# Performance work log

Measured on AMD Instinct MI355X. Metric: run time of the kernel, lower is better.

Reference implementation:

```python
import math
import jax, jax.numpy as jnp
from jax import lax
import numpy as np

D_MODEL = 4096
BATCH = 4
SEQ = 2048
DEPTH = 1
DEC_BATCH = 128
DEC_SEQ = 4

D_MIX = 2 * D_MODEL
D_M = D_MIX // 2
D_S = D_MIX - D_M
M_HEADS = 8
M_HEAD_IN = D_M // M_HEADS
M_V_DIM = D_M // M_HEADS
M_QK_DIM = M_V_DIM // 2
S_HEAD_DIM = 64
S_HEADS = D_S // S_HEAD_DIM
S_STATE = 128
S_GROUPS = 8
S_HPG = S_HEADS // S_GROUPS
CONV_DIM = D_S + 2 * S_GROUPS * S_STATE
CONV_K = 4
CHUNK = 64
PLE_DIM = 256
GATE_CAP = 15.0
EPS = 1e-6
IN_SIZES = (D_M, D_M, D_M, D_M, M_HEADS, M_HEADS, D_S, CONV_DIM, S_HEADS)
IN_COLS = 4 * D_M + 2 * M_HEADS + D_S + CONV_DIM + S_HEADS


def _rmsnorm(x, g):
    xf = x.astype(jnp.float32)
    y = xf * lax.rsqrt(jnp.mean(xf * xf, axis=-1, keepdims=True) + EPS)
    return (y * g.astype(jnp.float32)).astype(x.dtype)


def _softcap(x):
    return GATE_CAP * jnp.tanh(x / GATE_CAP)


def _causal_conv(u, buf, w, b):
    L = u.shape[1]
    full = jnp.concatenate([buf.astype(u.dtype), u], axis=1)
    y = b
    for j in range(CONV_K):
        y = y + full[:, j:j + L] * w[j]
    return y, full[:, full.shape[1] - (CONV_K - 1):]


def _to_chunks(t, nc, c):
    return jnp.moveaxis(t.reshape(t.shape[0], nc, c, *t.shape[2:]), 1, 0)


def _mlstm(q, k, v, ig, lf, C0, n0, m0):
    bsz, L = q.shape[:2]
    c = math.gcd(L, CHUNK)
    nc = L // c
    causal = jnp.tril(jnp.ones((c, c), dtype=bool))

    def step(carry, inp):
        C, n, m = carry
        qc, kc, vc, igc, lfc = inp
        b = jnp.cumsum(lfc, axis=1)
        dmat = jnp.where(causal[None, :, :, None],
                         b[:, :, None, :] - b[:, None, :, :] + igc[:, None, :, :], -jnp.inf)
        inter = b + m[:, None, :]
        m_t = jnp.maximum(inter, jnp.max(dmat, axis=2))
        w = jnp.exp(dmat - m_t[:, :, None, :])
        a_inter = jnp.exp(inter - m_t)
        s = jnp.einsum('bthd,bshd->btsh', qc, kc) * w
        num = jnp.einsum('btsh,bshv->bthv', s, vc) + a_inter[..., None] * jnp.einsum('bthd,bhdv->bthv', qc, C)
        den = jnp.sum(s, axis=2) + a_inter * jnp.einsum('bthd,bhd->bth', qc, n)
        h = num / jnp.maximum(jnp.abs(den), jnp.exp(-m_t))[..., None]
        b_end = b[:, -1]
        lw = b_end[:, None, :] - b + igc
        m_new = jnp.maximum(b_end + m, jnp.max(lw, axis=1))
        wk = jnp.exp(lw - m_new[:, None, :])
        decay = jnp.exp(b_end + m - m_new)
        C_new = decay[..., None, None] * C + jnp.einsum('bsh,bshd,bshv->bhdv', wk, kc, vc)
        n_new = decay[..., None] * n + jnp.einsum('bsh,bshd->bhd', wk, kc)
        return (C_new, n_new, m_new), h

    f32 = jnp.float32
    xs = tuple(_to_chunks(t.astype(f32), nc, c) for t in (q, k, v, ig, lf))
    (C, n, m), h = lax.scan(step, (C0.astype(f32), n0.astype(f32), m0.astype(f32)), xs)
    return jnp.moveaxis(h, 0, 1).reshape(bsz, L, M_HEADS, M_V_DIM), C, n, m


def _ssd(x, dt, la, bm, cm, h0):
    bsz, L = x.shape[:2]
    c = math.gcd(L, CHUNK)
    nc = L // c
    causal = jnp.tril(jnp.ones((c, c), dtype=bool))

    def step(h, inp):
        xc, dtc, lac, bc, cc = inp
        a = jnp.cumsum(lac, axis=1)
        decay = jnp.exp(jnp.where(causal[None, :, :, None, None], a[:, :, None] - a[:, None], -jnp.inf))
        xdt = xc * dtc[..., None]
        cb = jnp.einsum('btgn,bsgn->btsg', cc, bc)
        y = (jnp.einsum('btsg,btsgr,bsgrp->btgrp', cb, decay, xdt)
             + jnp.exp(a)[..., None] * jnp.einsum('btgn,bgrpn->btgrp', cc, h))
        a_end = a[:, -1]
        h_new = (jnp.exp(a_end)[..., None, None] * h
                 + jnp.einsum('bsgr,bsgrp,bsgn->bgrpn', jnp.exp(a_end[:, None] - a), xdt, bc))
        return h_new, y

    f32 = jnp.float32
    xs = tuple(_to_chunks(t.astype(f32), nc, c) for t in (x, dt, la, bm, cm))
    h, y = lax.scan(step, h0.astype(f32), xs)
    return jnp.moveaxis(y, 0, 1).reshape(bsz, L, S_GROUPS, S_HPG, S_HEAD_DIM), h


def _layer(x, p, m_conv0, m_C0, m_n0, m_m0, s_conv0, s_h0, w):
    (norm_in, w_in, b_ig, b_fg, m_conv_w, m_conv_b, w_q, w_k, m_norm,
     s_conv_w, s_conv_b, dt_bias, a_log, d_skip, s_norm, w_out, ple_proj, ple_gate, ple_norm) = w
    bsz, L, _ = x.shape
    f32 = jnp.float32
    xn = _rmsnorm(x, norm_in)
    proj = xn @ w_in
    u_m, v_m, o_m, z_m, ig, fg, z_s, xbc, dt = jnp.split(proj, np.cumsum(IN_SIZES)[:-1].tolist(), axis=-1)

    uc, m_conv1 = _causal_conv(u_m, m_conv0, m_conv_w, m_conv_b)
    uc = jax.nn.silu(uc).reshape(bsz, L, M_HEADS, M_HEAD_IN)
    q = jnp.einsum('blhe,hed->blhd', uc, w_q)
    k = jnp.einsum('blhe,hed->blhd', uc, w_k) * (M_QK_DIM ** -0.5)
    v = v_m.reshape(bsz, L, M_HEADS, M_V_DIM)
    ig = _softcap(ig.astype(f32) + b_ig)
    lf = jax.nn.log_sigmoid(_softcap(fg.astype(f32) + b_fg))
    hm, m_C1, m_n1, m_m1 = _mlstm(q, k, v, ig, lf, m_C0, m_n0, m_m0)
    hm = jax.nn.sigmoid(o_m.astype(f32)).reshape(bsz, L, M_HEADS, M_V_DIM) * hm
    hm = _rmsnorm(hm, m_norm.reshape(M_HEADS, M_V_DIM)).reshape(bsz, L, D_M).astype(x.dtype)
    hm = hm * jax.nn.silu(z_m)

    xc, s_conv1 = _causal_conv(xbc, s_conv0, s_conv_w, s_conv_b)
    xc = jax.nn.silu(xc)
    xs, bm, cm = jnp.split(xc, [D_S, D_S + S_GROUPS * S_STATE], axis=-1)
    xs = xs.reshape(bsz, L, S_GROUPS, S_HPG, S_HEAD_DIM).astype(f32)
    bm = bm.reshape(bsz, L, S_GROUPS, S_STATE)
    cm = cm.reshape(bsz, L, S_GROUPS, S_STATE)
    dt = jax.nn.softplus(dt.astype(f32) + dt_bias).reshape(bsz, L, S_GROUPS, S_HPG)
    a = -jnp.exp(a_log.astype(f32)).reshape(S_GROUPS, S_HPG)
    ys, s_h1 = _ssd(xs, dt, dt * a, bm, cm, s_h0.reshape(bsz, S_GROUPS, S_HPG, S_HEAD_DIM, S_STATE))
    ys = ys + d_skip.astype(f32).reshape(S_GROUPS, S_HPG, 1) * xs
    ys = ys.reshape(bsz, L, D_S).astype(x.dtype) * jax.nn.silu(z_s)
    ys = _rmsnorm(ys.reshape(bsz, L, S_GROUPS, D_S // S_GROUPS),
                  s_norm.reshape(S_GROUPS, D_S // S_GROUPS)).reshape(bsz, L, D_S)

    x = x + jnp.concatenate([hm, ys], axis=-1) @ w_out
    gate = jax.nn.sigmoid(_rmsnorm(x, ple_norm) @ ple_gate)
    x = x + gate * (p.astype(x.dtype) @ ple_proj)
    return x, (m_C1, m_n1, m_m1, m_conv1, s_h1.reshape(bsz, S_HEADS, S_HEAD_DIM, S_STATE), s_conv1)


def setup_inputs(seed: int = 0) -> dict:
    key = jax.random.key(seed)
    ks = jax.random.split(key, 32)
    nrm = jax.random.normal
    f32 = jnp.float32
    dt0 = jnp.exp(jax.random.uniform(ks[20], (DEPTH, S_HEADS), f32, math.log(1e-3), math.log(1e-1)))
    return {
        "x_prompt": nrm(ks[0], (BATCH, SEQ, D_MODEL), f32),
        "x_sample": nrm(ks[1], (DEC_BATCH, DEC_SEQ, D_MODEL), f32),
        "p_prompt": nrm(ks[2], (DEPTH, BATCH, SEQ, PLE_DIM), f32),
        "p_sample": nrm(ks[3], (DEPTH, DEC_BATCH, DEC_SEQ, PLE_DIM), f32),
        "state_m_C": 0.05 * nrm(ks[4], (DEPTH, DEC_BATCH, M_HEADS, M_QK_DIM, M_V_DIM), f32),
        "state_m_n": 0.05 * nrm(ks[5], (DEPTH, DEC_BATCH, M_HEADS, M_QK_DIM), f32),
        "state_m_m": nrm(ks[6], (DEPTH, DEC_BATCH, M_HEADS), f32),
        "state_m_conv": nrm(ks[7], (DEPTH, DEC_BATCH, CONV_K - 1, D_M), f32),
        "state_s_ssm": 0.1 * nrm(ks[8], (DEPTH, DEC_BATCH, S_HEADS, S_HEAD_DIM, S_STATE), f32),
        "state_s_conv": nrm(ks[9], (DEPTH, DEC_BATCH, CONV_K - 1, CONV_DIM), f32),
        "norm_in": 1.0 + 0.02 * nrm(ks[10], (DEPTH, D_MODEL), f32),
        "w_in": nrm(ks[11], (DEPTH, D_MODEL, IN_COLS), f32) * D_MODEL ** -0.5,
        "b_ig": -1.0 + 0.5 * nrm(ks[12], (DEPTH, M_HEADS), f32),
        "b_fg": 3.0 + 0.5 * nrm(ks[13], (DEPTH, M_HEADS), f32),
        "m_conv_w": 0.5 * nrm(ks[14], (DEPTH, CONV_K, D_M), f32),
        "m_conv_b": 0.02 * nrm(ks[15], (DEPTH, D_M), f32),
        "w_q": nrm(ks[16], (DEPTH, M_HEADS, M_HEAD_IN, M_QK_DIM), f32) * M_HEAD_IN ** -0.5,
        "w_k": nrm(ks[17], (DEPTH, M_HEADS, M_HEAD_IN, M_QK_DIM), f32) * M_HEAD_IN ** -0.5,
        "m_norm": 1.0 + 0.02 * nrm(ks[18], (DEPTH, D_M), f32),
        "s_conv_w": 0.5 * nrm(ks[19], (DEPTH, CONV_K, CONV_DIM), f32),
        "s_conv_b": 0.02 * nrm(ks[21], (DEPTH, CONV_DIM), f32),
        "dt_bias": dt0 + jnp.log(-jnp.expm1(-dt0)),
        "a_log": jnp.log(jax.random.uniform(ks[22], (DEPTH, S_HEADS), f32, 1.0, 16.0)),
        "d_skip": 1.0 + 0.1 * nrm(ks[23], (DEPTH, S_HEADS), f32),
        "s_norm": 1.0 + 0.02 * nrm(ks[24], (DEPTH, D_S), f32),
        "w_out": nrm(ks[25], (DEPTH, D_MIX, D_MODEL), f32) * D_MIX ** -0.5,
        "ple_proj": nrm(ks[26], (DEPTH, PLE_DIM, D_MODEL), f32) * PLE_DIM ** -0.5,
        "ple_gate": nrm(ks[27], (DEPTH, D_MODEL, D_MODEL), f32) * D_MODEL ** -0.5,
        "ple_norm": 1.0 + 0.02 * nrm(ks[28], (DEPTH, D_MODEL), f32),
        "final_norm": 1.0 + 0.02 * nrm(ks[29], (D_MODEL,), f32),
    }


def reference(x_prompt, x_sample, p_prompt, p_sample, state_m_C, state_m_n, state_m_m, state_m_conv,
              state_s_ssm, state_s_conv, norm_in, w_in, b_ig, b_fg, m_conv_w, m_conv_b, w_q, w_k, m_norm,
              s_conv_w, s_conv_b, dt_bias, a_log, d_skip, s_norm, w_out, ple_proj, ple_gate, ple_norm,
              final_norm):
    f32 = jnp.float32
    bp = x_prompt.shape[0]
    yp, ysm = x_prompt, x_sample
    new_p = [[] for _ in range(6)]
    new_s = [[] for _ in range(6)]
    for i in range(DEPTH):
        w = (norm_in[i], w_in[i], b_ig[i], b_fg[i], m_conv_w[i], m_conv_b[i], w_q[i], w_k[i], m_norm[i],
             s_conv_w[i], s_conv_b[i], dt_bias[i], a_log[i], d_skip[i], s_norm[i], w_out[i],
             ple_proj[i], ple_gate[i], ple_norm[i])
        yp, sp = _layer(yp, p_prompt[i],
                        jnp.zeros((bp, CONV_K - 1, D_M), x_prompt.dtype),
                        jnp.zeros((bp, M_HEADS, M_QK_DIM, M_V_DIM), f32),
                        jnp.zeros((bp, M_HEADS, M_QK_DIM), f32),
                        jnp.full((bp, M_HEADS), -jnp.inf, f32),
                        jnp.zeros((bp, CONV_K - 1, CONV_DIM), x_prompt.dtype),
                        jnp.zeros((bp, S_HEADS, S_HEAD_DIM, S_STATE), f32), w)
        ysm, ss = _layer(ysm, p_sample[i], state_m_conv[i], state_m_C[i], state_m_n[i], state_m_m[i],
                         state_s_conv[i], state_s_ssm[i], w)
        for lst, st in zip(new_p, sp):
            lst.append(st)
        for lst, st in zip(new_s, ss):
            lst.append(st)
    y_prompt = _rmsnorm(yp, final_norm)
    y_sample = _rmsnorm(ysm, final_norm)
    p_C, p_n, p_m, p_mconv, p_ssm, p_sconv = (jnp.stack(l) for l in new_p)
# ... rest of the reference not shown
```

## Files before the change

### kernel.hip

```cpp
#include <hip/hip_runtime.h>
#include <cstdio>

#ifndef PROBE_DUP
#define PROBE_DUP -1
#endif
#ifndef PG8_SP2
#define PG8_SP2 true
#endif
#ifndef MK_N_LAUNCHES
#define MK_N_LAUNCHES 1
#endif

#define GAS __attribute__((address_space(1)))
#define LAS __attribute__((address_space(3)))
typedef unsigned short bf16;
typedef unsigned v4u __attribute__((ext_vector_type(4)));
typedef unsigned v2u __attribute__((ext_vector_type(2)));
typedef float f32x4 __attribute__((ext_vector_type(4)));
typedef float f32x2 __attribute__((ext_vector_type(2)));
typedef short bf16x8 __attribute__((ext_vector_type(8)));

constexpr int NWAVES = 8, NTHREADS = 512;
constexpr int MTOK = 8704, MPR = 8192, DM = 4096, SEQ = 2048;
constexpr int NPROJ = 26624, NW1 = 26880, INCOLS = 26704;
constexpr int LDX = 4160, LDM = 8256, LDP = 320, LDQ = 576;
constexpr float EPS = 1e-6f;
enum { I_XP = 0, I_XS, I_PP, I_PS, I_MC, I_MN, I_MM, I_MCONV, I_SSSM, I_SCONV, I_NORMIN, I_WIN, I_BIG, I_BFG, I_MCW, I_MCB, I_WQ, I_WK, I_MNORM,
       I_SCW, I_SCB, I_DTB, I_ALOG, I_DSKIP, I_SNORM, I_WOUT, I_PLEPROJ, I_PLEGATE, I_PLENORM, I_FNORM, N_IN };
constexpr size_t O_Y = 0, O_PC = 35651584, O_PN = 39845888, O_PM = 39854080, O_PMCONV = 39854112, O_PSSM = 39903264, O_PSCONV = 42000416,
                 O_SC = 42074144, O_SN = 176291872, O_SM = 176554016, O_SMCONV = 176555040, O_SSSM = 178127904, O_SSCONV = 245236768, O_END = 247596064;
constexpr size_t MiB = 1u << 20;
constexpr size_t WS_CTL = 0, CTL_ZERO_BYTES = 4 * MiB;
constexpr size_t WS_NRM = 1 * MiB, WS_RS1 = 2 * MiB, WS_RS2 = 2 * MiB + 65536;
constexpr size_t WS_W1T = 4 * MiB, WS_W2T = 218 * MiB, WS_WGT = 283 * MiB, WS_WPT = 316 * MiB, WS_WQK = 319 * MiB, WS_XN = 324 * MiB, WS_PB = 394 * MiB,
                 WS_PROJ = 400 * MiB, WS_GATES = 842 * MiB, WS_UC = 851 * MiB, WS_QK = 921 * MiB, WS_XBC = 989 * MiB, WS_MG = 1091 * MiB, WS_SG = 1093 * MiB,
                 WS_MIX = 1098 * MiB, WS_X1 = 1236 * MiB, WS_X1G = 1372 * MiB, WS_PPB = 1442 * MiB,
                 WS_KWT = 1510 * MiB, WS_XWT = 1542 * MiB, WS_BMT = 1606 * MiB, WS_KWS = 1622 * MiB, WS_NALL = 1623 * MiB, WS_DENI = 1624 * MiB, WS_CS = 1625 * MiB, WS_MPD = 1626 * MiB, WS_END = 1627 * MiB;
constexpr size_t WS_NUMI = WS_UC, WS_INTER = WS_XN, WS_YI = WS_W1T, WS_YS = WS_W1T + 64 * MiB, WS_VT = WS_W1T + 128 * MiB;
constexpr int CW_TMO = 0, CW_BAR = 4096;
constexpr int LDSCTL_OFF = 131072, LDS_BYTES = 147456;

__device__ __forceinline__ unsigned f2bf(float f) { unsigned u = __builtin_bit_cast(unsigned, f); return (u + 0x7fffu + ((u >> 16) & 1u)) >> 16; }
typedef __bf16 bf16x2_t __attribute__((ext_vector_type(2)));
__device__ __forceinline__ unsigned pk2(float lo, float hi) { const f32x2 v = {lo, hi}; return __builtin_bit_cast(unsigned, __builtin_convertvector(v, bf16x2_t)); }
__device__ __forceinline__ float bflo(unsigned w) { return __builtin_bit_cast(float, w << 16); }
__device__ __forceinline__ float bfhi(unsigned w) { return __builtin_bit_cast(float, w & 0xffff0000u); }
__device__ __forceinline__ float bf2f(bf16 b) { return __builtin_bit_cast(float, (unsigned)b << 16); }
__device__ __forceinline__ float sigm(float x) { return 1.f / (1.f + __expf(-x)); }
__device__ __forceinline__ float silu(float x) { return x / (1.f + __expf(-x)); }
__device__ __forceinline__ float softplus(float x) { return fmaxf(x, 0.f) + log1pf(__expf(-fabsf(x))); }
__device__ __forceinline__ float softcap(float x) { return 15.f * tanhf(x * (1.f / 15.f)); }
__device__ __forceinline__ float wave_sum(float v) {
#pragma unroll
    for (int o = 1; o < 64; o <<= 1) v += __shfl_xor(v, o);
    return v;
}
#define LDS_WAIT() asm volatile("s_waitcnt lgkmcnt(0)" ::: "memory")

namespace pg8 {
constexpr int BM = 256, BK = 64, HALF = 128, HTB = HALF * BK * 2, STAGE_BYTES = 8 * HTB, NXCD = 8, WGM = 8;
__host__ __device__ __forceinline__ int lds_byte(int r, int c) { const int st = (r >> 4) * 2 + (c >> 5), rr = r & 15, cc = c & 31, ob = rr * 64 + cc * 2; return st * 1024 + (ob ^ (((ob >> 9) & 1) << 5)); }
__host__ __device__ __forceinline__ void stage_rc(int b, int& R, int& C) { const int st = b / 1024, sb = b % 1024, swz = sb ^ (((sb >> 9) & 1) << 5); R = (st >> 1) * 16 + swz / 64; C = (st & 1) * 32 + (swz % 64) / 2; }
__host__ __device__ __forceinline__ int perm32(int rho) { const int n = rho >> 4, i = rho & 15; return 8 * (i >> 2) + 4 * n + (i & 3); }
struct Unit { int pm, pn; };
struct Gemm { const bf16* A; const bf16* Bt; int lda, ldb, K; };
struct Order {
    int nM, nN, nwg, G, c, kshift, kmul, rep;
    __device__ void init(int nM_, int nN_, int G_, int c_, int kshift_ = 0, int kmul_ = 0, int rep_ = 1) { nM = nM_; nN = nN_; nwg = nM * nN; G = G_; c = c_; kshift = kshift_; kmul = kmul_; rep = rep_; }
    __device__ bool next(int i, Unit& u) const {
        const int L = i * G + c; if (L >= nwg * rep) return false;
        int wgid = (rep == 1) ? L : (L % nwg); { const int q = nwg / NXCD, r = nwg % NXCD, xcd = wgid % NXCD, off = wgid / NXCD; wgid = (xcd < r ? xcd * (q + 1) : r * (q + 1) + (xcd - r) * q) + off; }
        const int nig = WGM * nN, gid = wgid / nig, fm = gid * WGM, gsz = (nM - fm) < WGM ? (nM - fm) : WGM;
        u.pm = fm + ((wgid % nig) % gsz); u.pn = (wgid % nig) / gsz; return true;
    }
    __device__ __forceinline__ int a_koff(const Unit& u) const { return (u.pn >> kshift) * kmul; }
    __device__ __forceinline__ void a_ready(const Unit&) const {}
    __device__ __forceinline__ void done(const Unit&) const {}
};

template <class Epi, class Sched, bool ALIGN_EPI = true, bool SP2 = PG8_SP2>
__device__ __forceinline__ void gemm_phase(LAS unsigned char* lds, const Gemm g, const Sched& S, const Epi& E) {
    const int tid = threadIdx.x, wid = __builtin_amdgcn_readfirstlane(tid >> 6), lane = tid & 63, wr = wid >> 2, wc = wid & 3, fr = lane & 15, fq = lane >> 4;
    const int K = g.K, nt = K / BK;
    unsigned voffA[2], voffB[2];
#pragma unroll
    for (int i = 0; i < 2; ++i) { int R, C; stage_rc(tid * 16 + i * 8192, R, C); const int Rb = Epi::PERM ? ((R & ~31) + perm32(R & 31)) : R;
        voffA[i] = (unsigned)(R * g.lda + C) * 2u; voffB[i] = (unsigned)(Rb * g.ldb + C) * 2u; }
    const size_t kstep = (size_t)(BK * 2);
    const size_t hstepA = (size_t)HALF * g.lda * 2, hstepB = (size_t)HALF * g.ldb * 2;
    const size_t tstepA = 2 * hstepA, tstepB = 2 * hstepB;
    const unsigned ldsw = (unsigned)wid * 1024u;
    const int aoff = lds_byte(wr * 64 + fr, fq * 8), boff = lds_byte(wc * 32 + fr, fq * 8);
#define PG8_SA(b, h) (((b) * 2 + (h)) * HTB)
#define PG8_SB(b, h) ((4 + (b) * 2 + (h)) * HTB)
#define PG8_STAGE(bufoff, gbase, voff) do { _Pragma("unroll") for (int _i = 0; _i < 2; ++_i) \
        __builtin_amdgcn_global_load_lds((const unsigned*)((const char*)(gbase) + (voff)[_i]), (LAS unsigned*)(lds + (bufoff) + ldsw + _i * 8192), 16, 0, 0); } while (0)
#define PG8_LDA(dst, b, h) do { _Pragma("unroll") for (int m = 0; m < 4; ++m) _Pragma("unroll") for (int k = 0; k < 2; ++k) dst[m][k] = *(const LAS bf16x8*)(lds + PG8_SA(b, h) + aoff + m * 2048 + k * 1024); } while (0)
#define PG8_LDB(dst, b, h) do { _Pragma("unroll") for (int n = 0; n < 2; ++n) _Pragma("unroll") for (int k = 0; k < 2; ++k) dst[n][k] = *(const LAS bf16x8*)(lds + PG8_SB(b, h) + boff + n * 2048 + k * 1024); } while (0)
#define PG8_MMA(ai, bj, At, Bt) do { __builtin_amdgcn_s_setprio(1); _Pragma("unroll") for (int m = 0; m < 4; ++m) _Pragma("unroll") for (int n = 0; n < 2; ++n) _Pragma("unroll") for (int k = 0; k < 2; ++k) \
        acc[ai][bj][m][n] = __builtin_amdgcn_mfma_f32_16x16x32_bf16(Bt[n][k], At[m][k], acc[ai][bj][m][n], 0, 0, 0); __builtin_amdgcn_s_setprio(0); } while (0)
#define PG8_WAIT_V(n) asm volatile("s_waitcnt vmcnt(" #n ")" ::: "memory")
#define PG8_WAIT_L(n) asm volatile("s_waitcnt lgkmcnt(" #n ")" ::: "memory")
#define PG8_BAR __builtin_amdgcn_s_barrier()
#define PG8_SCHED __builtin_amdgcn_sched_barrier(0)
    Unit cur, nxt; int ui = 0;
    if (!S.next(0, cur)) return;
    f32x4 acc[2][2][4][2];
#pragma unroll
    for (int a = 0; a < 2; ++a)
#pragma unroll
        for (int b = 0; b < 2; ++b)
#pragma unroll
            for (int m = 0; m < 4; ++m)
#pragma unroll
                for (int n = 0; n < 2; ++n) acc[a][b][m][n] = (f32x4){0.f, 0.f, 0.f, 0.f};
    bf16x8 At[4][2], B0[2][2], B1[2][2];
    const char* cA = (const char*)g.A + (size_t)cur.pm * tstepA + (size_t)S.a_koff(cur) * 2; const char* cB = (const char*)g.Bt + (size_t)cur.pn * tstepB;
    S.a_ready(cur);
    if constexpr (SP2) {
    PG8_STAGE(PG8_SB(0, 0), cB, voffB); PG8_STAGE(PG8_SB(0, 1), cB + hstepB, voffB); PG8_STAGE(PG8_SA(0, 0), cA, voffA); PG8_STAGE(PG8_SA(0, 1), cA + hstepA, voffA);
    if (wr == 1) PG8_BAR;
    PG8_WAIT_V(2); PG8_BAR;
    PG8_STAGE(PG8_SB(1, 0), cB + kstep, voffB); PG8_STAGE(PG8_SA(1, 0), cA + kstep, voffA); PG8_STAGE(PG8_SB(1, 1), cB + hstepB + kstep, voffB);
    PG8_WAIT_V(6); PG8_BAR;
    } else {
    PG8_STAGE(PG8_SB(0, 0), cB, voffB); PG8_STAGE(PG8_SA(0, 0), cA, voffA); PG8_STAGE(PG8_SB(0, 1), cB + hstepB, voffB); PG8_STAGE(PG8_SA(0, 1), cA + hstepA, voffA);
    if (wr == 1) PG8_BAR;
    PG8_WAIT_V(4); PG8_BAR;
    PG8_STAGE(PG8_SB(1, 0), cB + kstep, voffB); PG8_STAGE(PG8_SA(1, 0), cA + kstep, voffA); PG8_STAGE(PG8_SB(1, 1), cB + hstepB + kstep, voffB);
    PG8_WAIT_V(6); PG8_BAR;
    }
    for (;;) {
        const bool has_next = S.next(ui + 1, nxt);
        const char* nA = has_next ? (const char*)g.A + (size_t)nxt.pm * tstepA + (size_t)S.a_koff(nxt) * 2 : cA; const char* nB = has_next ? (const char*)g.Bt + (size_t)nxt.pn * tstepB : cB;
        for (int t = 0; t < nt; t += 2) {
            const bool last = (t == nt - 2);
            const char* a1 = cA + (size_t)(t + 1) * kstep;
            const char* a2 = last ? nA : cA + (size_t)(t + 2) * kstep; const char* b2 = last ? nB : cB + (size_t)(t + 2) * kstep;
            const char* a3 = a2 + kstep; const char* b3 = b2 + kstep;
            if (last && has_next) S.a_ready(nxt);
            if constexpr (SP2) {
            PG8_LDB(B0, 0, 0); PG8_LDB(B1, 0, 1); PG8_SCHED; PG8_LDA(At, 0, 0); PG8_STAGE(PG8_SA(1, 1), a1 + hstepA, voffA);
            PG8_WAIT_V(8); PG8_WAIT_L(0); PG8_BAR; PG8_MMA(0, 0, At, B0); PG8_MMA(0, 1, At, B1); PG8_BAR; PG8_SCHED;
            PG8_LDA(At, 0, 1); PG8_STAGE(PG8_SB(0, 0), b2, voffB); PG8_STAGE(PG8_SB(0, 1), b2 + hstepB, voffB); PG8_STAGE(PG8_SA(0, 0), a2, voffA);
            PG8_WAIT_V(8); PG8_WAIT_L(0); PG8_BAR; PG8_MMA(1, 0, At, B0); PG8_MMA(1, 1, At, B1); PG8_BAR; PG8_SCHED;
            PG8_LDB(B0, 1, 0); PG8_LDB(B1, 1, 1); PG8_SCHED; PG8_LDA(At, 1, 0); PG8_STAGE(PG8_SA(0, 1), a2 + hstepA, voffA);
            PG8_WAIT_V(8); PG8_WAIT_L(0); PG8_BAR; PG8_MMA(0, 0, At, B0); PG8_MMA(0, 1, At, B1); PG8_BAR; PG8_SCHED;
            PG8_LDA(At, 1, 1); PG8_STAGE(PG8_SB(1, 0), b3, voffB); PG8_STAGE(PG8_SB(1, 1), b3 + hstepB, voffB); PG8_STAGE(PG8_SA(1, 0), a3, voffA);
            PG8_WAIT_V(8); PG8_WAIT_L(0); PG8_BAR; PG8_MMA(1, 0, At, B0); PG8_MMA(1, 1, At, B1); PG8_BAR; PG8_SCHED;
            } else {
            PG8_LDB(B0, 0, 0); PG8_SCHED; PG8_LDA(At, 0, 0); PG8_STAGE(PG8_SA(1, 1), a1 + hstepA, voffA);
            PG8_WAIT_L(8); PG8_BAR; PG8_WAIT_L(0); PG8_MMA(0, 0, At, B0); PG8_BAR; PG8_SCHED;
            PG8_LDB(B1, 0, 1); PG8_STAGE(PG8_SB(0, 0), b2, voffB);
            PG8_BAR; PG8_WAIT_L(0); PG8_MMA(0, 1, At, B1); PG8_BAR;
            PG8_LDA(At, 0, 1); PG8_STAGE(PG8_SA(0, 0), a2, voffA);
            PG8_BAR; PG8_WAIT_L(0); PG8_MMA(1, 0, At, B0); PG8_BAR; PG8_SCHED;
            PG8_STAGE(PG8_SB(0, 1), b2 + hstepB, voffB);
            PG8_WAIT_V(6); PG8_BAR; PG8_MMA(1, 1, At, B1); PG8_BAR;
            PG8_LDB(B0, 1, 0); PG8_SCHED; PG8_LDA(At, 1, 0); PG8_STAGE(PG8_SA(0, 1), a2 + hstepA, voffA);
            PG8_WAIT_L(8); PG8_BAR; PG8_WAIT_L(0); PG8_MMA(0, 0, At, B0); PG8_BAR; PG8_SCHED;
            PG8_LDB(B1, 1, 1); PG8_STAGE(PG8_SB(1, 0), b3, voffB);
            PG8_BAR; PG8_WAIT_L(0); PG8_MMA(0, 1, At, B1); PG8_BAR;
            PG8_LDA(At, 1, 1); PG8_STAGE(PG8_SA(1, 0), a3, voffA);
            PG8_BAR; PG8_WAIT_L(0); PG8_MMA(1, 0, At, B0); PG8_BAR; PG8_SCHED;
            PG8_STAGE(PG8_SB(1, 1), b3 + hstepB, voffB);
            PG8_WAIT_V(6); PG8_BAR; PG8_MMA(1, 1, At, B1); PG8_BAR;
            }
        }
        if constexpr (ALIGN_EPI) { if (wr == 0) PG8_BAR; }
        E(acc, cur, wr, wc, fr, fq); S.done(cur);
        if (!has_next) break;
#pragma unroll
        for (int a = 0; a < 2; ++a)
#pragma unroll
            for (int b = 0; b < 2; ++b)
#pragma unroll
                for (int m = 0; m < 4; ++m)
#pragma unroll
                    for (int n = 0; n < 2; ++n) acc[a][b][m][n] = (f32x4){0.f, 0.f, 0.f, 0.f};
        cur = nxt; cA = nA; cB = nB; ++ui;
        if constexpr (ALIGN_EPI) { if (wr == 1) PG8_BAR; }
    }
    PG8_WAIT_V(0);
    if constexpr (!ALIGN_EPI) { if (wr == 0) PG8_BAR; }
    PG8_BAR;
#undef PG8_SA
#undef PG8_SB
#undef PG8_STAGE
#undef PG8_LDA
#undef PG8_LDB
#undef PG8_MMA
#undef PG8_WAIT_V
#undef PG8_WAIT_L
#undef PG8_BAR
#undef PG8_SCHED
}

struct EpiBf16 {
    static constexpr bool PERM = true;
    bf16* O; int ldc;
    __device__ __forceinline__ void operator()(const f32x4 (&acc)[2][2][4][2], const Unit& u, int wr, int wc, int fr, int fq) const {
        const int row0 = u.pm * BM + wr * 64 + fr, col0 = u.pn * BM + wc * 32 + 8 * fq;
#pragma unroll
        for (int ai = 0; ai < 2; ++ai)
#pragma unroll
            for (int m = 0; m < 4; ++m) { bf16* rowp = O + (size_t)(row0 + ai * HALF + m * 16) * ldc + col0;
#pragma unroll
                for (int bj = 0; bj < 2; ++bj) { const f32x4 v0 = acc[ai][bj][m][0], v1 = acc[ai][bj][m][1];
                    v4u w; w.x = pk2(v0[0], v0[1]); w.y = pk2(v0[2], v0[3]); w.z = pk2(v1[0], v1[1]); w.w = pk2(v1[2], v1[3]);
                    *(v4u*)(rowp + bj * HALF) = w; } }
    }
};
struct EpiProj {
    static constexpr bool PERM = true;
    bf16* O; float* Gt;
    __device__ __forceinline__ void operator()(const f32x4 (&acc)[2][2][4][2], const Unit& u, int wr, int wc, int fr, int fq) const {
        const int row0 = u.pm * BM + wr * 64 + fr;
        if (u.pn < 104) {
            const int col0 = u.pn * BM + wc * 32 + 8 * fq;
#pragma unroll
            for (int ai = 0; ai < 2; ++ai)
#pragma unroll
                for (int m = 0; m < 4; ++m) { bf16* rowp = O + (size_t)(row0 + ai * HALF + m * 16) * NPROJ + col0;
#pragma unroll
                    for (int bj = 0; bj < 2; ++bj) { const f32x4 v0 = acc[ai][bj][m][0], v1 = acc[ai][bj][m][1];
                        v4u w; w.x = pk2(v0[0], v0[1]); w.y = pk2(v0[2], v0[3]); w.z = pk2(v1[0], v1[1]); w.w = pk2(v1[2], v1[3]);
                        *(v4u*)(rowp + bj * HALF) = w; } }
        } else {
            const int col0 = wc * 32 + 8 * fq;
#pragma unroll
            for (int ai = 0; ai < 2; ++ai)
#pragma unroll
                for (int m = 0; m < 4; ++m) { float* rowp = Gt + (size_t)(row0 + ai * HALF + m * 16) * 256 + col0;
#pragma unroll
                    for (int bj = 0; bj < 2; ++bj)
#pragma unroll
                        for (int n = 0; n < 2; ++n) *(f32x4*)(rowp + bj * HALF + 4 * n) = acc[ai][bj][m][n]; }
        }
    }
};
struct EpiX1 {
    static constexpr bool PERM = false;
    const float* xp; const float* xs; const float* gn; float* X1; bf16* X1G; float* RS; float ssw;
    __device__ __forceinline__ void operator()(const f32x4 (&acc)[2][2][4][2], const Unit& u, int wr, int wc, int fr, int fq) const {
        const int row0 = u.pm * BM + wr * 64 + fr, col0 = u.pn * BM + wc * 32 + 4 * fq;
#pragma unroll
        for (int ai = 0; ai < 2; ++ai)
#pragma unroll
            for (int m = 0; m < 4; ++m) { const int row = row0 + ai * HALF + m * 16;
                const float* xrow = (row < MPR ? xp + (size_t)row * DM : xs + (size_t)(row - MPR) * DM) + col0; const size_t off = (size_t)row * DM + col0; float ss = 0.f;
#pragma unroll
                for (int bj = 0; bj < 2; ++bj)
#pragma unroll
                    for (int n = 0; n < 2; ++n) { const int co = bj * HALF + n * 16; const f32x4 v = *(const f32x4*)(xrow + co) + acc[ai][bj][m][n];
                        *(f32x4*)(X1 + off + co) = v; ss += (v[0] * v[0] + v[1] * v[1]) + (v[2] * v[2] + v[3] * v[3]);
                        const f32x4 gv = *(const f32x4*)(gn + col0 + co); v2u w; w.x = pk2(v[0] * gv[0], v[1] * gv[1]); w.y = pk2(v[2] * gv[2], v[3] * gv[3]);
                        *(v2u*)(X1G + (size_t)row * LDX + col0 + co) = w; }
                ss += __shfl_xor(ss, 16); ss += __shfl_xor(ss, 32);
                if (fq == 0) atomicAdd(RS + row, ss * ssw); }
    }
};
struct EpiGate {
    static constexpr bool PERM = false;
    const float* X1; const bf16* PP; const float* RS1; float* out; float* RS2; float ssw;
    __device__ __forceinline__ void operator()(const f32x4 (&acc)[2][2][4][2], const Unit& u, int wr, int wc, int fr, int fq) const {
        const int row0 = u.pm * BM + wr * 64 + fr, col0 = u.pn * BM + wc * 32 + 4 * fq;
#pragma unroll
        for (int ai = 0; ai < 2; ++ai)
#pragma unroll
            for (int m = 0; m < 4; ++m) { const int row = row0 + ai * HALF + m * 16; const size_t off = (size_t)row * DM + col0; float ss = 0.f;
                const float rstd = rsqrtf(RS1[row] * (1.f / DM) + EPS);
#pragma unroll
                for (int bj = 0; bj < 2; ++bj)
#pragma unroll
                    for (int n = 0; n < 2; ++n) { const int co = bj * HALF + n * 16; const f32x4 a = acc[ai][bj][m][n] * rstd; const v2u pw = *(const v2u*)(PP + off + co);
                        const f32x4 x1 = *(const f32x4*)(X1 + off + co); f32x4 v;
                        v[0] = x1[0] + sigm(a[0]) * bflo(pw.x); v[1] = x1[1] + sigm(a[1]) * bfhi(pw.x); v[2] = x1[2] + sigm(a[2]) * bflo(pw.y); v[3] = x1[3] + sigm(a[3]) * bfhi(pw.y);
                        *(f32x4*)(out + off + co) = v; ss += (v[0] * v[0] + v[1] * v[1]) + (v[2] * v[2] + v[3] * v[3]); }
                ss += __shfl_xor(ss, 16); ss += __shfl_xor(ss, 32);
                if (fq == 0) atomicAdd(RS2 + row, ss * ssw); }
    }
};
}

#define XB_TMO      128
#define XB_XCNT(j)  (256  + 64 * (j))
#define XB_XSUB(j)  (1280 + 64 * (j))
#define XB_XGEN(j)  (2304 + 64 * (j))
#define XB_TOP      3328
#define XB_TOPGEN   3392
#define XCD_BAR_WORDS 3456
#define XB_SPIN_CAP (1u << 18)
__device__ __forceinline__ unsigned xb_ld(unsigned* p)              { return __hip_atomic_load(p, __ATOMIC_RELAXED, __HIP_MEMORY_SCOPE_AGENT); }
__device__ __forceinline__ unsigned xb_add(unsigned* p, unsigned v) { return __hip_atomic_fetch_add(p, v, __ATOMIC_RELAXED, __HIP_MEMORY_SCOPE_AGENT); }
__device__ __forceinline__ unsigned xb_xcc_id() { return (unsigned)__builtin_amdgcn_s_getreg((3 << 11) | 20) & 0xFu; }
#define XB_SPIN(cond, bar) do { unsigned _sp = 0; while (cond) { __builtin_amdgcn_s_sleep(1); \
    if ((++_sp & 255u) == 0u) { if (xb_ld(&(bar)[XB_TMO])) break; if (_sp > XB_SPIN_CAP) { atomicAdd(&(bar)[XB_TMO], 1u); break; } } } } while (0)
struct XcdBarrier { unsigned* bar; unsigned x; volatile LAS unsigned* st; };
__device__ __forceinline__ XcdBarrier xcd_barrier_post(unsigned* bar, volatile LAS unsigned* st) {
    XcdBarrier b; b.bar = bar; b.x = xb_xcc_id(); b.st = st;
    if (threadIdx.x == 0) (void)xb_add(&bar[XB_XCNT(b.x)], 1u);
    return b;
}
__device__ __forceinline__ void xcd_barrier_complete(unsigned* bar, unsigned x, unsigned& nloc, unsigned& nx) {
    const unsigned G = gridDim.x * gridDim.y * gridDim.z;
    unsigned sum, cnt, mine, sp = 0u;
    for (;;) {
        sum = 0u; cnt = 0u; mine = 0u;
#pragma unroll
        for (unsigned j = 0; j < 16; ++j) { const unsigned c = xb_ld(&bar[XB_XCNT(j)]); sum += c; cnt += (c > 0u) ? 1u : 0u; mine = (j == x) ? c : mine; }
        if (sum == G) break;
        __builtin_amdgcn_s_sleep(1);
        if ((++sp & 255u) == 0u) { if (xb_ld(&bar[XB_TMO])) break; if (sp > XB_SPIN_CAP) { atomicAdd(&bar[XB_TMO], 1u); break; } }
    }
    nloc = mine > 0u ? mine : 1u; nx = cnt > 0u ? cnt : 1u;
}
__device__ __forceinline__ void xcd_barrier(const XcdBarrier& b) {
    asm volatile("s_waitcnt vmcnt(0)" ::: "memory");
    __syncthreads();
    if (threadIdx.x == 0) {
        unsigned* bar = b.bar;
        __builtin_amdgcn_s_waitcnt(0);
        unsigned nloc = b.st[0], nx = b.st[1];
// ... 619 lines not shown
#pragma unroll
      for (int t = 0; t < 4; ++t) { float tot = 0.f;
#pragma unroll
          for (int w = 0; w < 8; ++w) tot += ssS[w * 4 + t];
          const float rstd = rsqrtf(tot * (1.f / 512.f) + EPS); const int col = hd * 64 + p;
          MIX[(size_t)(rowb + t) * LDM + 4096 + col] = (bf16)f2bf(pre[t] * rstd * snorm[col]); } }
    __syncthreads();
}


__global__ void __launch_bounds__(NTHREADS, 2) mk_fwd(Args args) {
    extern __shared__ __attribute__((aligned(16))) unsigned char lds_raw[];
    LAS unsigned char* lds = (LAS unsigned char*)lds_raw;
    volatile LAS unsigned* MISC = (volatile LAS unsigned*)(lds + LDSCTL_OFF);
    const int tid = threadIdx.x, lane = tid & 63, wave = __builtin_amdgcn_readfirstlane(tid >> 6);
    const int G = gridDim.x, bid = blockIdx.x;
    const int gw = bid * NWAVES + wave, NGW = G * NWAVES, gt = bid * NTHREADS + tid, NGT = G * NTHREADS;
    unsigned char* ws = args.ws;
    unsigned* ctl = (unsigned*)(ws + WS_CTL);
    if (tid < 64) MISC[tid] = 0u;
    __syncthreads();
    XcdBarrier bar; bar.bar = ctl + CW_BAR; bar.x = 0; bar.st = nullptr;
    if (MK_N_LAUNCHES == 1) bar = xcd_barrier_post(ctl + CW_BAR, MISC + 8);
#define GRID_BAR() do { if (MK_N_LAUNCHES == 1) xcd_barrier(bar); } while (0)
    const int lo = args.ph_lo, hi = args.ph_hi;
#define IN(k) (lo <= (k) && (k) < hi)
#define BOTH(k) (IN(k) && IN((k) + 1))

    if (IN(0)) {
#pragma nounroll
        for (int rep = 0; rep < (PROBE_DUP == 0 ? 2 : 1); ++rep) p0_prologue(args, lds, gw, NGW, lane, wave);
        if (BOTH(0)) GRID_BAR(); }
    if (IN(1)) {
        pg8::Gemm g{(const bf16*)(ws + WS_XN), (const bf16*)(ws + WS_W1T), LDX, LDX, DM}; pg8::Order S; S.init(MTOK / 256, NW1 / 256, G, bid, 0, 0, PROBE_DUP == 1 ? 2 : 1);
        pg8::EpiProj E{(bf16*)(ws + WS_PROJ), (float*)(ws + WS_GATES)};
        pg8::gemm_phase<pg8::EpiProj, pg8::Order>(lds, g, S, E);
        if (BOTH(1)) GRID_BAR();
    }
    if (IN(2)) {
        const bf16* PROJ = (const bf16*)(ws + WS_PROJ);
#pragma nounroll
        for (int rep = 0; rep < (PROBE_DUP == 2 ? 2 : 1); ++rep) {
        gate_scans(args, gw, NGW, lane);
        conv_part<4096, 8, true>(PROJ, nullptr, args.in[I_MCW], args.in[I_MCB], (bf16*)(ws + WS_UC), LDX, args.out + O_PMCONV, gt, NGT);
        conv_part<4096, 4, false>(PROJ, args.in[I_MCONV], args.in[I_MCW], args.in[I_MCB], (bf16*)(ws + WS_UC), LDX, args.out + O_SMCONV, gt, NGT);
        conv_part<6144, 8, true>(PROJ + 20480, nullptr, args.in[I_SCW], args.in[I_SCB], (bf16*)(ws + WS_XBC), 6144, args.out + O_PSCONV, gt, NGT);
        conv_part<6144, 4, false>(PROJ + 20480, args.in[I_SCONV], args.in[I_SCW], args.in[I_SCB], (bf16*)(ws + WS_XBC), 6144, args.out + O_SSCONV, gt, NGT); }
        if (BOTH(2)) GRID_BAR();
    }
    if (IN(3)) {
        if (bid == 0 && wave == 0) mlstm_m_carry(args, lane);
        { pg8::Gemm g{(const bf16*)(ws + WS_UC), (const bf16*)(ws + WS_WQK), LDX, LDQ, 512}; pg8::Order S; S.init(MTOK / 256, 16, G, bid, 1, 512, PROBE_DUP == 3 ? 2 : 1);
          pg8::EpiBf16 E{(bf16*)(ws + WS_QK), DM};
          pg8::gemm_phase<pg8::EpiBf16, pg8::Order>(lds, g, S, E); }
        { pg8::Gemm g{(const bf16*)(ws + WS_PB), (const bf16*)(ws + WS_WPT), LDP, LDP, 256}; pg8::Order S; S.init(MTOK / 256, 16, G, bid, 0, 0, PROBE_DUP == 3 ? 2 : 1);
          pg8::EpiBf16 E{(bf16*)(ws + WS_PPB), DM};
          pg8::gemm_phase<pg8::EpiBf16, pg8::Order>(lds, g, S, E); }
        if (BOTH(3)) GRID_BAR();
    }
    if (IN(4)) {
#pragma nounroll
        for (int rep = 0; rep < (PROBE_DUP == 40 ? 2 : 1); ++rep) for (int it = bid; it < 1024; it += G) m1_unit(args, lds, it, tid, lane, wave);
#pragma nounroll
        for (int rep = 0; rep < (PROBE_DUP == 41 ? 2 : 1); ++rep) for (int it = bid; it < 1024; it += G) s1_unit(args, lds, it, tid, lane, wave);
        if (BOTH(4)) GRID_BAR();
    }
    if (IN(5)) {
        if (bid >= G - 32) nscan_item(args, bid - (G - 32), tid);
#pragma nounroll
        for (int rep = 0; rep < (PROBE_DUP == 50 ? 2 : 1); ++rep)
        for (int it = bid; it < 256; it += G) { if (it < 128) m2_item(args, lds, it, tid, lane, wave); else s2_item(args, lds, it - 128, tid, lane, wave); }
#pragma nounroll
        for (int rep = 0; rep < (PROBE_DUP == 52 ? 2 : 1); ++rep) for (int it = bid; it < 1024; it += G) mlstm_sample_item(args, lds, it, tid, lane, wave);
#pragma nounroll
        for (int rep = 0; rep < (PROBE_DUP == 53 ? 2 : 1); ++rep) for (int it = bid; it < 1024; it += G) ssd_sample_item(args, lds, it, tid, lane, wave);
        if (BOTH(5)) GRID_BAR();
    }
    if (IN(6)) {
#pragma nounroll
        for (int rep = 0; rep < (PROBE_DUP == 6 ? 2 : 1); ++rep) { m3_pass(args, gw, NGW, lane); s3_pass(args, gw, NGW, lane); }
        if (BOTH(6)) GRID_BAR();
    }
    if (IN(7)) {
        pg8::Gemm g{(const bf16*)(ws + WS_MIX), (const bf16*)(ws + WS_W2T), LDM, LDM, 8192}; pg8::Order S; S.init(MTOK / 256, 16, G, bid, 0, 0, PROBE_DUP == 7 ? 2 : 1);
        pg8::EpiX1 E{args.in[I_XP], args.in[I_XS], args.in[I_PLENORM], (float*)(ws + WS_X1), (bf16*)(ws + WS_X1G), (float*)(ws + WS_RS1), PROBE_DUP == 7 ? 0.5f : 1.f};
        pg8::gemm_phase<pg8::EpiX1, pg8::Order>(lds, g, S, E);
        if (BOTH(7)) GRID_BAR();
    }
    if (IN(8)) {
        pg8::Gemm g{(const bf16*)(ws + WS_X1G), (const bf16*)(ws + WS_WGT), LDX, LDX, DM}; pg8::Order S; S.init(MTOK / 256, 16, G, bid, 0, 0, PROBE_DUP == 8 ? 2 : 1);
        pg8::EpiGate E{(const float*)(ws + WS_X1), (const bf16*)(ws + WS_PPB), (const float*)(ws + WS_RS1), args.out + O_Y, (float*)(ws + WS_RS2), PROBE_DUP == 8 ? 0.5f : 1.f};
        pg8::gemm_phase<pg8::EpiGate, pg8::Order>(lds, g, S, E);
        if (BOTH(8)) GRID_BAR();
    }
    if (IN(9)) {
        const float* RS2 = (const float*)(ws + WS_RS2); const float* fn = args.in[I_FNORM]; float* Y = args.out + O_Y;
        for (int i = gt; i < MTOK * 1024; i += NGT) { const int row = i >> 10, c4 = (i & 1023) * 4;
            const float rstd = rsqrtf(RS2[row] * (1.f / DM) + EPS);
            const f32x4 g4 = *(const f32x4*)(fn + c4); f32x4 v = *(f32x4*)(Y + (size_t)row * DM + c4);
            v = v * rstd * g4; *(f32x4*)(Y + (size_t)row * DM + c4) = v; }
    }
#undef IN
#undef BOTH
#undef GRID_BAR
}

extern "C" void kernel_launch(void* const* d_in, const int* in_sizes, int n_in, void* d_out, int out_size, void* d_ws, size_t ws_size, hipStream_t stream) {
    static int grid = 0;
    if (grid == 0) {
        if (n_in != N_IN || (size_t)out_size != O_END || ws_size < WS_END) { fprintf(stderr, "kernel_launch: unexpected sizes n_in %d out %d ws %zu\n", n_in, out_size, ws_size); grid = -1; return; }
        int dev = 0, cus = 0, per_cu = 0;
        if (hipGetDevice(&dev) != hipSuccess || hipDeviceGetAttribute(&cus, hipDeviceAttributeMultiprocessorCount, dev) != hipSuccess) { grid = -1; return; }
        if (hipFuncSetAttribute((const void*)mk_fwd, hipFuncAttributeMaxDynamicSharedMemorySize, LDS_BYTES) != hipSuccess) { fprintf(stderr, "kernel_launch: hipFuncSetAttribute failed\n"); grid = -1; return; }
        if (hipOccupancyMaxActiveBlocksPerMultiprocessor(&per_cu, (const void*)mk_fwd, NTHREADS, LDS_BYTES) != hipSuccess || per_cu < 1) { fprintf(stderr, "kernel_launch: occupancy query says %d\n", per_cu); }
        (void)hipGetLastError();
        grid = cus;
    }
    if (grid < 0) return;
    if (hipMemsetAsync((char*)d_ws + WS_CTL, 0, CTL_ZERO_BYTES, stream) != hipSuccess) return;
    Args a{};
    for (int i = 0; i < N_IN; ++i) a.in[i] = (const float*)d_in[i];
    a.out = (float*)d_out; a.ws = (unsigned char*)d_ws;
    constexpr int NPH = 10;
    if (MK_N_LAUNCHES == 1) { a.ph_lo = 0; a.ph_hi = NPH; hipLaunchKernelGGL(mk_fwd, dim3(grid), dim3(NTHREADS), LDS_BYTES, stream, a); }
    else for (int p = 0; p < NPH; ++p) { a.ph_lo = p; a.ph_hi = p + 1; hipLaunchKernelGGL(mk_fwd, dim3(grid), dim3(NTHREADS), LDS_BYTES, stream, a); }
}
```

Measured before the change: 3.885 ms.

## Split-K the sample-token rows of the output and gate GEMMs into fp32 slabs

The 512 decode-token rows (the last two 256-row M tiles) are taken out of the out-projection and gate GEMMs and computed with an 8-way split-K schedule that writes partial fp32 sums to workspace slabs. Reduction passes then sum the slabs and apply the residual, PLE-norm scaling, gate sigmoid and final RMSNorm for those rows, adding a new phase and grid barrier. The goal is to fix the tail imbalance, where the 34-tile M dimension leaves the last tiles underfilling the CUs. In exchange it adds slab write and read traffic, extra barriers, and atomic row-sum updates.

```diff
diff --git a/kernel.hip b/kernel.hip
--- a/kernel.hip
+++ b/kernel.hip
@@ -37,6 +37,7 @@
                  WS_MIX = 1098 * MiB, WS_X1 = 1236 * MiB, WS_X1G = 1372 * MiB, WS_PPB = 1442 * MiB,
                  WS_KWT = 1510 * MiB, WS_XWT = 1542 * MiB, WS_BMT = 1606 * MiB, WS_KWS = 1622 * MiB, WS_NALL = 1623 * MiB, WS_DENI = 1624 * MiB, WS_CS = 1625 * MiB, WS_MPD = 1626 * MiB, WS_END = 1627 * MiB;
 constexpr size_t WS_NUMI = WS_UC, WS_INTER = WS_XN, WS_YI = WS_W1T, WS_YS = WS_W1T + 64 * MiB, WS_VT = WS_W1T + 128 * MiB;
+constexpr size_t WS_SLAB2 = WS_W1T, WS_SLAB3 = WS_W1T + 64 * MiB;
 constexpr int CW_TMO = 0, CW_BAR = 4096;
 constexpr int LDSCTL_OFF = 131072, LDS_BYTES = 147456;
 
@@ -62,7 +63,7 @@
 __host__ __device__ __forceinline__ int lds_byte(int r, int c) { const int st = (r >> 4) * 2 + (c >> 5), rr = r & 15, cc = c & 31, ob = rr * 64 + cc * 2; return st * 1024 + (ob ^ (((ob >> 9) & 1) << 5)); }
 __host__ __device__ __forceinline__ void stage_rc(int b, int& R, int& C) { const int st = b / 1024, sb = b % 1024, swz = sb ^ (((sb >> 9) & 1) << 5); R = (st >> 1) * 16 + swz / 64; C = (st & 1) * 32 + (swz % 64) / 2; }
 __host__ __device__ __forceinline__ int perm32(int rho) { const int n = rho >> 4, i = rho & 15; return 8 * (i >> 2) + 4 * n + (i & 3); }
-struct Unit { int pm, pn; };
+struct Unit { int pm, pn, ks; };
 struct Gemm { const bf16* A; const bf16* Bt; int lda, ldb, K; };
 struct Order {
     int nM, nN, nwg, G, c, kshift, kmul, rep;
@@ -71,13 +72,22 @@
         const int L = i * G + c; if (L >= nwg * rep) return false;
         int wgid = (rep == 1) ? L : (L % nwg); { const int q = nwg / NXCD, r = nwg % NXCD, xcd = wgid % NXCD, off = wgid / NXCD; wgid = (xcd < r ? xcd * (q + 1) : r * (q + 1) + (xcd - r) * q) + off; }
         const int nig = WGM * nN, gid = wgid / nig, fm = gid * WGM, gsz = (nM - fm) < WGM ? (nM - fm) : WGM;
-        u.pm = fm + ((wgid % nig) % gsz); u.pn = (wgid % nig) / gsz; return true;
+        u.pm = fm + ((wgid % nig) % gsz); u.pn = (wgid % nig) / gsz; u.ks = 0; return true;
     }
     __device__ __forceinline__ int a_koff(const Unit& u) const { return (u.pn >> kshift) * kmul; }
+    __device__ __forceinline__ int b_koff(const Unit&) const { return 0; }
     __device__ __forceinline__ void a_ready(const Unit&) const {}
     __device__ __forceinline__ void done(const Unit&) const {}
 };
 
+struct SplitOrder {
+    int G, c, pm0, kchunk;
+    __device__ bool next(int i, Unit& u) const { const int L = i * G + c; if (L >= 256) return false; u.pm = pm0 + (L >> 7); u.pn = (L >> 3) & 15; u.ks = L & 7; return true; }
+    __device__ __forceinline__ int a_koff(const Unit& u) const { return u.ks * kchunk; }
+    __device__ __forceinline__ int b_koff(const Unit& u) const { return u.ks * kchunk; }
+    __device__ __forceinline__ void a_ready(const Unit&) const {}
+    __device__ __forceinline__ void done(const Unit&) const {}
+};
 template <class Epi, class Sched, bool ALIGN_EPI = true, bool SP2 = PG8_SP2>
 __device__ __forceinline__ void gemm_phase(LAS unsigned char* lds, const Gemm g, const Sched& S, const Epi& E) {
     const int tid = threadIdx.x, wid = __builtin_amdgcn_readfirstlane(tid >> 6), lane = tid & 63, wr = wid >> 2, wc = wid & 3, fr = lane & 15, fq = lane >> 4;
@@ -115,7 +125,7 @@
 #pragma unroll
                 for (int n = 0; n < 2; ++n) acc[a][b][m][n] = (f32x4){0.f, 0.f, 0.f, 0.f};
     bf16x8 At[4][2], B0[2][2], B1[2][2];
-    const char* cA = (const char*)g.A + (size_t)cur.pm * tstepA + (size_t)S.a_koff(cur) * 2; const char* cB = (const char*)g.Bt + (size_t)cur.pn * tstepB;
+    const char* cA = (const char*)g.A + (size_t)cur.pm * tstepA + (size_t)S.a_koff(cur) * 2; const char* cB = (const char*)g.Bt + (size_t)cur.pn * tstepB + (size_t)S.b_koff(cur) * 2;
     S.a_ready(cur);
     if constexpr (SP2) {
     PG8_STAGE(PG8_SB(0, 0), cB, voffB); PG8_STAGE(PG8_SB(0, 1), cB + hstepB, voffB); PG8_STAGE(PG8_SA(0, 0), cA, voffA); PG8_STAGE(PG8_SA(0, 1), cA + hstepA, voffA);
@@ -132,7 +142,7 @@
     }
     for (;;) {
         const bool has_next = S.next(ui + 1, nxt);
-        const char* nA = has_next ? (const char*)g.A + (size_t)nxt.pm * tstepA + (size_t)S.a_koff(nxt) * 2 : cA; const char* nB = has_next ? (const char*)g.Bt + (size_t)nxt.pn * tstepB : cB;
+        const char* nA = has_next ? (const char*)g.A + (size_t)nxt.pm * tstepA + (size_t)S.a_koff(nxt) * 2 : cA; const char* nB = has_next ? (const char*)g.Bt + (size_t)nxt.pn * tstepB + (size_t)S.b_koff(nxt) * 2 : cB;
         for (int t = 0; t < nt; t += 2) {
             const bool last = (t == nt - 2);
             const char* a1 = cA + (size_t)(t + 1) * kstep;
@@ -239,6 +249,21 @@
         }
     }
 };
+struct EpiSlab {
+    static constexpr bool PERM = false;
+    float* slab;
+    __device__ __forceinline__ void operator()(const f32x4 (&acc)[2][2][4][2], const Unit& u, int wr, int wc, int fr, int fq) const {
+        const int row0 = u.pm * BM - MPR + wr * 64 + fr, col0 = u.pn * BM + wc * 32 + 4 * fq;
+#pragma unroll
+        for (int ai = 0; ai < 2; ++ai)
+#pragma unroll
+            for (int m = 0; m < 4; ++m) { float* rowp = slab + ((size_t)u.ks * 512 + row0 + ai * HALF + m * 16) * DM + col0;
+#pragma unroll
+                for (int bj = 0; bj < 2; ++bj)
+#pragma unroll
+                    for (int n = 0; n < 2; ++n) *(f32x4*)(rowp + bj * HALF + n * 16) = acc[ai][bj][m][n]; }
+    }
+};
 struct EpiX1 {
     static constexpr bool PERM = false;
     const float* xp; const float* xs; const float* gn; float* X1; bf16* X1G; float* RS; float ssw;
@@ -1024,20 +1049,50 @@
         if (BOTH(6)) GRID_BAR();
     }
     if (IN(7)) {
-        pg8::Gemm g{(const bf16*)(ws + WS_MIX), (const bf16*)(ws + WS_W2T), LDM, LDM, 8192}; pg8::Order S; S.init(MTOK / 256, 16, G, bid, 0, 0, PROBE_DUP == 7 ? 2 : 1);
-        pg8::EpiX1 E{args.in[I_XP], args.in[I_XS], args.in[I_PLENORM], (float*)(ws + WS_X1), (bf16*)(ws + WS_X1G), (float*)(ws + WS_RS1), PROBE_DUP == 7 ? 0.5f : 1.f};
-        pg8::gemm_phase<pg8::EpiX1, pg8::Order>(lds, g, S, E);
+        { pg8::Gemm g{(const bf16*)(ws + WS_MIX), (const bf16*)(ws + WS_W2T), LDM, LDM, 8192}; pg8::Order S; S.init(MPR / 256, 16, G, bid, 0, 0, PROBE_DUP == 7 ? 2 : 1);
+          pg8::EpiX1 E{args.in[I_XP], args.in[I_XS], args.in[I_PLENORM], (float*)(ws + WS_X1), (bf16*)(ws + WS_X1G), (float*)(ws + WS_RS1), PROBE_DUP == 7 ? 0.5f : 1.f};
+          pg8::gemm_phase<pg8::EpiX1, pg8::Order>(lds, g, S, E); }
+        { pg8::Gemm g{(const bf16*)(ws + WS_MIX), (const bf16*)(ws + WS_W2T), LDM, LDM, 1024}; pg8::SplitOrder S{G, bid, MPR / 256, 1024};
+          pg8::EpiSlab E{(float*)(ws + WS_SLAB2)};
+          pg8::gemm_phase<pg8::EpiSlab, pg8::SplitOrder>(lds, g, S, E); }
         if (BOTH(7)) GRID_BAR();
     }
     if (IN(8)) {
-        pg8::Gemm g{(const bf16*)(ws + WS_X1G), (const bf16*)(ws + WS_WGT), LDX, LDX, DM}; pg8::Order S; S.init(MTOK / 256, 16, G, bid, 0, 0, PROBE_DUP == 8 ? 2 : 1);
-        pg8::EpiGate E{(const float*)(ws + WS_X1), (const bf16*)(ws + WS_PPB), (const float*)(ws + WS_RS1), args.out + O_Y, (float*)(ws + WS_RS2), PROBE_DUP == 8 ? 0.5f : 1.f};
-        pg8::gemm_phase<pg8::EpiGate, pg8::Order>(lds, g, S, E);
+        { const float* SL = (const float*)(ws + WS_SLAB2); const float* gn = args.in[I_PLENORM]; float* X1 = (float*)(ws + WS_X1); bf16* X1G = (bf16*)(ws + WS_X1G); float* RS1 = (float*)(ws + WS_RS1);
+          for (int it = gw; it < 512 * 4; it += NGW) { const int rl = it >> 2, qd = it & 3, row = MPR + rl; float ss = 0.f;
+#pragma unroll
+              for (int j = 0; j < 4; ++j) { const int c = qd * 1024 + j * 256 + lane * 4; f32x4 v = *(const f32x4*)(args.in[I_XS] + (size_t)rl * DM + c);
+#pragma unroll
+                  for (int ks = 0; ks < 8; ++ks) v += *(const f32x4*)(SL + ((size_t)ks * 512 + rl) * DM + c);
+                  *(f32x4*)(X1 + (size_t)row * DM + c) = v; ss += (v[0] * v[0] + v[1] * v[1]) + (v[2] * v[2] + v[3] * v[3]);
+                  const f32x4 gv = *(const f32x4*)(gn + c); v2u w; w.x = pk2(v[0] * gv[0], v[1] * gv[1]); w.y = pk2(v[2] * gv[2], v[3] * gv[3]); *(v2u*)(X1G + (size_t)row * LDX + c) = w; }
+              ss = wave_sum(ss); if (lane == 0) atomicAdd(RS1 + row, ss); } }
+        { pg8::Gemm g{(const bf16*)(ws + WS_X1G), (const bf16*)(ws + WS_WGT), LDX, LDX, DM}; pg8::Order S; S.init(MPR / 256, 16, G, bid, 0, 0, PROBE_DUP == 8 ? 2 : 1);
+          pg8::EpiGate E{(const float*)(ws + WS_X1), (const bf16*)(ws + WS_PPB), (const float*)(ws + WS_RS1), args.out + O_Y, (float*)(ws + WS_RS2), PROBE_DUP == 8 ? 0.5f : 1.f};
+          pg8::gemm_phase<pg8::EpiGate, pg8::Order>(lds, g, S, E); }
         if (BOTH(8)) GRID_BAR();
     }
     if (IN(9)) {
-        const float* RS2 = (const float*)(ws + WS_RS2); const float* fn = args.in[I_FNORM]; float* Y = args.out + O_Y;
-        for (int i = gt; i < MTOK * 1024; i += NGT) { const int row = i >> 10, c4 = (i & 1023) * 4;
+        pg8::Gemm g{(const bf16*)(ws + WS_X1G), (const bf16*)(ws + WS_WGT), LDX, LDX, 512}; pg8::SplitOrder S{G, bid, MPR / 256, 512};
+        pg8::EpiSlab E{(float*)(ws + WS_SLAB3)};
+        pg8::gemm_phase<pg8::EpiSlab, pg8::SplitOrder>(lds, g, S, E);
+        if (BOTH(9)) GRID_BAR();
+    }
+    if (IN(10)) {
+        const float* RS1 = (const float*)(ws + WS_RS1); const float* RS2 = (const float*)(ws + WS_RS2); const float* fn = args.in[I_FNORM]; float* Y = args.out + O_Y;
+        { const float* SL = (const float*)(ws + WS_SLAB3); const float* X1 = (const float*)(ws + WS_X1); const bf16* PP = (const bf16*)(ws + WS_PPB);
+          for (int rl = gw; rl < 512; rl += NGW) { const int row = MPR + rl; const float rstd1 = rsqrtf(RS1[row] * (1.f / DM) + EPS); f32x4 x2[16]; float ss = 0.f;
+#pragma unroll
+              for (int j = 0; j < 16; ++j) { const int c = j * 256 + lane * 4; f32x4 a = *(const f32x4*)(SL + (size_t)rl * DM + c);
+#pragma unroll
+                  for (int ks = 1; ks < 8; ++ks) a += *(const f32x4*)(SL + ((size_t)ks * 512 + rl) * DM + c);
+                  const v2u pw = *(const v2u*)(PP + (size_t)row * DM + c); const f32x4 x1 = *(const f32x4*)(X1 + (size_t)row * DM + c); a = a * rstd1; f32x4 v;
+                  v[0] = x1[0] + sigm(a[0]) * bflo(pw.x); v[1] = x1[1] + sigm(a[1]) * bfhi(pw.x); v[2] = x1[2] + sigm(a[2]) * bflo(pw.y); v[3] = x1[3] + sigm(a[3]) * bfhi(pw.y);
+                  x2[j] = v; ss += (v[0] * v[0] + v[1] * v[1]) + (v[2] * v[2] + v[3] * v[3]); }
+              const float rstd = rsqrtf(wave_sum(ss) * (1.f / DM) + EPS);
+#pragma unroll
+              for (int j = 0; j < 16; ++j) { const int c = j * 256 + lane * 4; const f32x4 g4 = *(const f32x4*)(fn + c); *(f32x4*)(Y + (size_t)row * DM + c) = x2[j] * rstd * g4; } } }
+        for (int i = gt; i < MPR * 1024; i += NGT) { const int row = i >> 10, c4 = (i & 1023) * 4;
             const float rstd = rsqrtf(RS2[row] * (1.f / DM) + EPS);
             const f32x4 g4 = *(const f32x4*)(fn + c4); f32x4 v = *(f32x4*)(Y + (size_t)row * DM + c4);
             v = v * rstd * g4; *(f32x4*)(Y + (size_t)row * DM + c4) = v; }
@@ -1063,7 +1118,7 @@
     Args a{};
     for (int i = 0; i < N_IN; ++i) a.in[i] = (const float*)d_in[i];
     a.out = (float*)d_out; a.ws = (unsigned char*)d_ws;
-    constexpr int NPH = 10;
+    constexpr int NPH = 11;
     if (MK_N_LAUNCHES == 1) { a.ph_lo = 0; a.ph_hi = NPH; hipLaunchKernelGGL(mk_fwd, dim3(grid), dim3(NTHREADS), LDS_BYTES, stream, a); }
     else for (int p = 0; p < NPH; ++p) { a.ph_lo = p; a.ph_hi = p + 1; hipLaunchKernelGGL(mk_fwd, dim3(grid), dim3(NTHREADS), LDS_BYTES, stream, a); }
 }
```

Result: faster. 3.706 ms (-4.6%).
